# Kernel tuning notes

Hardware: AMD Instinct MI355X
Metric: run time of the kernel (lower is better)

## Reference

```python
import jax
import jax.numpy as jnp
from jax import lax
import numpy as np

D_MODEL = 1024
BATCH = 16
SEQ = 256
DEPTH = 2
DEC_BATCH = 2
DEC_SEQ = 4096
PAST_LEN = 512

GRID_W = 64
Q_BLOCK = 128
ROPE_THETA = 10000.0
EPS = 1e-6

GQA_HEADS = 8
GQA_KV_HEADS = 2
GQA_REP = GQA_HEADS // GQA_KV_HEADS
GQA_HEAD_DIM = 64
GQA_WIDTH = GQA_HEADS * GQA_HEAD_DIM
GQA_KV_WIDTH = GQA_KV_HEADS * GQA_HEAD_DIM
GLA_HEADS = 4
GLA_DK = 64
GLA_DV = 128
GLA_WIDTH = GLA_HEADS * GLA_DV
GLA_K_WIDTH = GLA_HEADS * GLA_DK
GLA_RANK = 16
GLA_NORMALIZER = 16.0
GLA_CHUNK = 64
MLA_HEADS = 4
MLA_Q_LORA = 256
MLA_KV_LORA = 256
MLA_NOPE_DIM = 64
MLA_ROPE_DIM = 32
MLA_V_DIM = 128
MLA_WIDTH = MLA_HEADS * MLA_V_DIM

IN_SPLITS = (GQA_WIDTH, GQA_KV_WIDTH, GQA_KV_WIDTH, GQA_WIDTH,
             GLA_K_WIDTH, GLA_K_WIDTH, GLA_WIDTH, GLA_WIDTH, GLA_RANK, GLA_RANK,
             MLA_Q_LORA, MLA_KV_LORA, MLA_ROPE_DIM, MLA_WIDTH,
             D_MODEL, D_MODEL, D_MODEL)
N_IN = sum(IN_SPLITS)


def rms_norm(x, g):
    xf = x.astype(jnp.float32)
    y = xf * lax.rsqrt(jnp.mean(xf * xf, axis=-1, keepdims=True) + EPS)
    return (y * g.astype(jnp.float32)).astype(x.dtype)


def rope_1d(x, pos):
    half = x.shape[-1] // 2
    freqs = ROPE_THETA ** (-jnp.arange(half, dtype=jnp.float32) / half)
    ang = pos[:, None] * freqs
    ang = ang.reshape((1, ang.shape[0]) + (1,) * (x.ndim - 3) + (half,))
    cos, sin = jnp.cos(ang), jnp.sin(ang)
    xf = x.astype(jnp.float32)
    x1, x2 = xf[..., :half], xf[..., half:]
    return jnp.concatenate([x1 * cos - x2 * sin, x1 * sin + x2 * cos], axis=-1).astype(x.dtype)


def axial_rope(x, row, col):
    h = x.shape[-1] // 2
    return jnp.concatenate([rope_1d(x[..., :h], row), rope_1d(x[..., h:], col)], axis=-1)


def block_attention(q, k, v):
    b, nq, g, r, dq = q.shape
    dv = v.shape[-1]
    scale = dq ** -0.5
    qb = q.reshape(b, nq // Q_BLOCK, Q_BLOCK, g, r, dq).swapaxes(0, 1)

    def one_block(qi):
        s = jnp.einsum('bqgrd,bkgd->bgrqk', qi, k).astype(jnp.float32) * scale
        p = jax.nn.softmax(s, axis=-1).astype(v.dtype)
        return jnp.einsum('bgrqk,bkgv->bqgrv', p, v)

    o = lax.map(one_block, qb)
    return o.swapaxes(0, 1).reshape(b, nq, g * r, dv)


def gla_chunked(q, k, v, log_a, s0):
    b, n, h, dk = q.shape
    dv = v.shape[-1]
    nc = n // GLA_CHUNK

    def chunks(t):
        return t.astype(jnp.float32).reshape((b, nc, GLA_CHUNK) + t.shape[2:]).swapaxes(0, 1)

    mask = jnp.tril(jnp.ones((GLA_CHUNK, GLA_CHUNK), dtype=bool))[None, :, :, None, None]

    def step(s, inp):
        qc, kc, vc, gc = inp
        cum = jnp.cumsum(gc, axis=1)
        last = cum[:, -1]
        o_inter = jnp.einsum('bchk,bhkv->bchv', qc * jnp.exp(cum), s)
        decay = jnp.exp(jnp.where(mask, cum[:, :, None] - cum[:, None, :], -jnp.inf))
        att = jnp.einsum('bihk,bjhk,bijhk->bhij', qc, kc, decay)
        o_intra = jnp.einsum('bhij,bjhv->bihv', att, vc)
        s_new = jnp.exp(last)[..., None] * s + jnp.einsum(
            'bjhk,bjhv->bhkv', kc * jnp.exp(last[:, None] - cum), vc)
        return s_new, o_inter + o_intra

    s_fin, o = lax.scan(step, s0.astype(jnp.float32), (chunks(q), chunks(k), chunks(v), chunks(log_a)))
    return o.swapaxes(0, 1).reshape(b, n, h, dv), s_fin


def gla_bidirectional(q, k, v, la_f, la_b, s0_f, s0_b):
    flip = lambda t: jnp.flip(t, axis=1)
    o_f, s_f = gla_chunked(q, k, v, la_f, s0_f)
    o_b, s_b = gla_chunked(flip(q), flip(k), flip(v), flip(la_b), s0_b)
    return o_f + flip(o_b), s_f, s_b


def modulation(cond, w, b):
    m = (jax.nn.silu(cond) @ w + b)[..., None, :]
    return jnp.split(m, 3, axis=-1)


def mixer(h, p, pos, cache):
    bsz, n, _ = h.shape
    z = h @ p['w_in']
    offs = [int(i) for i in np.cumsum(IN_SPLITS)[:-1]]
    (qa, ka, va, ga, qg, kg, vg, gg, rf, rb,
     qlat, kvlat, kr, gc, m1, m2, m3) = jnp.split(z, offs, axis=-1)
    is_ctx = cache is None

    qa = rms_norm(qa.reshape(bsz, n, GQA_KV_HEADS, GQA_REP, GQA_HEAD_DIM), p['g_q_norm'])
    ka = rms_norm(ka.reshape(bsz, n, GQA_KV_HEADS, GQA_HEAD_DIM), p['g_k_norm'])
    va = va.reshape(bsz, n, GQA_KV_HEADS, GQA_HEAD_DIM)
    if is_ctx:
        k_all, v_all = ka, va
    else:
        row, col = pos
        qa = axial_rope(qa, row, col)
        k_all = jnp.concatenate([cache['gqa_k'].astype(h.dtype), axial_rope(ka, row, col)], axis=1)
        v_all = jnp.concatenate([cache['gqa_v'].astype(h.dtype), va], axis=1)
    y_a = block_attention(qa, k_all, v_all).reshape(bsz, n, GQA_WIDTH)
    y_a = (y_a * jax.nn.silu(ga)) @ p['w_o_gqa']

    qg = qg.reshape(bsz, n, GLA_HEADS, GLA_DK) * (GLA_DK ** -0.5)
    kg = kg.reshape(bsz, n, GLA_HEADS, GLA_DK)
    vg = vg.reshape(bsz, n, GLA_HEADS, GLA_DV)
    la_f = jax.nn.log_sigmoid((rf @ p['w_gla_decay_fwd'] + p['b_gla_decay_fwd']).astype(jnp.float32))
    la_b = jax.nn.log_sigmoid((rb @ p['w_gla_decay_bwd'] + p['b_gla_decay_bwd']).astype(jnp.float32))
    la_f = la_f.reshape(bsz, n, GLA_HEADS, GLA_DK) / GLA_NORMALIZER
    la_b = la_b.reshape(bsz, n, GLA_HEADS, GLA_DK) / GLA_NORMALIZER
    if is_ctx:
        s0_f = jnp.zeros((bsz, GLA_HEADS, GLA_DK, GLA_DV), jnp.float32)
        s0_b = s0_f
    else:
        s0_f, s0_b = cache['gla_fwd'], cache['gla_bwd']
    o_g, s_f, s_b = gla_bidirectional(qg, kg, vg, la_f, la_b, s0_f, s0_b)
    o_g = rms_norm(o_g.astype(h.dtype), p['g_gla_out']).reshape(bsz, n, GLA_WIDTH)
    y_b = (o_g * jax.nn.silu(gg)) @ p['w_o_gla']

    cq = (rms_norm(qlat, p['g_mla_q']) @ p['w_mla_uq']).reshape(bsz, n, MLA_HEADS, MLA_NOPE_DIM + MLA_ROPE_DIM)
    q_nope, q_rope = cq[..., :MLA_NOPE_DIM], cq[..., MLA_NOPE_DIM:]
    ckv = rms_norm(kvlat, p['g_mla_kv'])
    if is_ctx:
        ckv_all, kr_all = ckv, kr
    else:
        q_rope = axial_rope(q_rope, row, col)
        kr_lat = axial_rope(kr[:, :, None, :], row, col)[:, :, 0]
        ckv_all = jnp.concatenate([cache['mla_ckv'].astype(h.dtype), ckv], axis=1)
        kr_all = jnp.concatenate([cache['mla_krope'].astype(h.dtype), kr_lat], axis=1)
    nk = ckv_all.shape[1]
    kv = (ckv_all @ p['w_mla_ukv']).reshape(bsz, nk, MLA_HEADS, MLA_NOPE_DIM + MLA_V_DIM)
    k_nope, v_c = kv[..., :MLA_NOPE_DIM], kv[..., MLA_NOPE_DIM:]
    k_c = jnp.concatenate(
        [k_nope, jnp.broadcast_to(kr_all[:, :, None, :], (bsz, nk, MLA_HEADS, MLA_ROPE_DIM))], axis=-1)
    q_c = jnp.concatenate([q_nope, q_rope], axis=-1)[:, :, :, None, :]
    y_c = block_attention(q_c, k_c, v_c).reshape(bsz, n, MLA_WIDTH)
    y_c = (y_c * jax.nn.silu(gc)) @ p['w_o_mla']

    merged = jax.nn.sigmoid(m1) * y_a + jax.nn.sigmoid(m2) * y_b + jax.nn.sigmoid(m3) * y_c
    out = merged @ p['w_out']
    ctx_tensors = (ka, va, ckv, kr, s_f, s_b) if is_ctx else None
    return out, ctx_tensors


def setup_inputs(seed: int = 0) -> dict:
    key = jax.random.key(seed)
    keys = iter(jax.random.split(key, 40))
    L, D = DEPTH, D_MODEL

    def nrm(shape, scale):
        return jax.random.normal(next(keys), shape, jnp.float32) * scale

    return {
        'x_prompt': nrm((BATCH, SEQ, D), 1.0),
        'x_sample': nrm((DEC_BATCH, DEC_SEQ, D), 1.0),
        'cache_gqa_k': nrm((DEC_BATCH, DEPTH, PAST_LEN, GQA_KV_HEADS, GQA_HEAD_DIM), 1.0),
        'cache_gqa_v': nrm((DEC_BATCH, DEPTH, PAST_LEN, GQA_KV_HEADS, GQA_HEAD_DIM), 1.0),
        'cache_mla_ckv': nrm((DEC_BATCH, DEPTH, PAST_LEN, MLA_KV_LORA), 1.0),
        'cache_mla_krope': nrm((DEC_BATCH, DEPTH, PAST_LEN, MLA_ROPE_DIM), 1.0),
        'state_gla_fwd': nrm((DEC_BATCH, DEPTH, GLA_HEADS, GLA_DK, GLA_DV), 0.5),
        'state_gla_bwd': nrm((DEC_BATCH, DEPTH, GLA_HEADS, GLA_DK, GLA_DV), 0.5),
        'c': nrm((DEC_BATCH, D), 1.0),
        'c_ctx': nrm((D,), 1.0),
        'w_mod': nrm((L, D, 3 * D), 0.5 * D ** -0.5),
        'b_mod': nrm((L, 3 * D), 0.02),
        'g_pre': 1.0 + nrm((L, D), 0.02),
        'g_post': 1.0 + nrm((L, D), 0.02),
        'w_in': nrm((L, D, N_IN), D ** -0.5),
        'g_q_norm': 1.0 + nrm((L, GQA_HEAD_DIM), 0.02),
        'g_k_norm': 1.0 + nrm((L, GQA_HEAD_DIM), 0.02),
        'w_gla_decay_fwd': nrm((L, GLA_RANK, GLA_K_WIDTH), GLA_RANK ** -0.5),
        'b_gla_decay_fwd': nrm((L, GLA_K_WIDTH), 0.1),
        'w_gla_decay_bwd': nrm((L, GLA_RANK, GLA_K_WIDTH), GLA_RANK ** -0.5),
        'b_gla_decay_bwd': nrm((L, GLA_K_WIDTH), 0.1),
        'g_gla_out': 1.0 + nrm((L, GLA_DV), 0.02),
        'g_mla_q': 1.0 + nrm((L, MLA_Q_LORA), 0.02),
        'g_mla_kv': 1.0 + nrm((L, MLA_KV_LORA), 0.02),
        'w_mla_uq': nrm((L, MLA_Q_LORA, MLA_HEADS * (MLA_NOPE_DIM + MLA_ROPE_DIM)), MLA_Q_LORA ** -0.5),
        'w_mla_ukv': nrm((L, MLA_KV_LORA, MLA_HEADS * (MLA_NOPE_DIM + MLA_V_DIM)), MLA_KV_LORA ** -0.5),
        'w_o_gqa': nrm((L, GQA_WIDTH, D), GQA_WIDTH ** -0.5),
        'w_o_gla': nrm((L, GLA_WIDTH, D), GLA_WIDTH ** -0.5),
        'w_o_mla': nrm((L, MLA_WIDTH, D), MLA_WIDTH ** -0.5),
        'w_out': nrm((L, D, D), D ** -0.5),
    }

# ... rest of the reference not shown
```

## Files before the change

kernel.hip:

```cpp
#include <hip/hip_runtime.h>
#include <hip/hip_cooperative_groups.h>
#include <cstdio>
namespace cg = cooperative_groups;

typedef unsigned short bfr;
typedef __attribute__((ext_vector_type(8))) short bf16x8;
typedef __attribute__((ext_vector_type(4))) float f32x4;
typedef __attribute__((ext_vector_type(4))) unsigned u32x4;
typedef __attribute__((ext_vector_type(2))) unsigned u32x2;

#define NROWS 12288
#define NCTX 4096
#define ZLD 6976
#define LDT 72
#define SMEM_SHORTS (4 * 128 * LDT)

#define C_QA 0
#define C_KA 512
#define C_VA 640
#define C_GA 768
#define C_QG 1280
#define C_KG 1536
#define C_VG 1792
#define C_GG 2304
// ... 1045 lines not shown
      int i = cc >> 3, c8 = cc & 7;
      const bfr* rb = (const bfr*)&n_v[ii];
#pragma unroll
      for (int e = 0; e < 8; e++) Vt[(c8 * 8 + e) * LDT + i] = rb[e];
    }
    __syncthreads();
    if (c + 1 < nc) prefetch(c + 1);
    f32x4 stn[4];
    const int i = 16 * wid + l15;
    const int tok = dir ? (N - 1 - (c * 64 + i)) : (c * 64 + i);
    bfr* og = OG + (long)(rowbase + tok) * 512 + h * 128 + vs0 + 4 * g;
#pragma unroll
    for (int vt = 0; vt < 4; vt++) {
      f32x4 oc = (f32x4){0.f, 0.f, 0.f, 0.f};
      stn[vt] = st[vt] * el;
#pragma unroll
      for (int kk = 0; kk < 2; kk++) {
        bf16x8 vf = *(const bf16x8*)(Vt + (16 * vt + l15) * LDT + kk * 32 + g * 8);
        bf16x8 sf = *(const bf16x8*)(St + (16 * vt + l15) * LDT + kk * 32 + g * 8);
        oc = mfma16(vf, *(bf16x8*)&c_at[kk], oc);
        oc = mfma16(sf, *(bf16x8*)&c_qe[kk], oc);
        stn[vt] = mfma16(vf, *(bf16x8*)&c_kl[kk], stn[vt]);
      }
      u32x2 ov;
      ov.x = pack2(oc[0], oc[1]);
      ov.y = pack2(oc[2], oc[3]);
      *(u32x2*)(og + 16 * vt) = ov;
    }
    __syncthreads();
#pragma unroll
    for (int vt = 0; vt < 4; vt++) {
      st[vt] = stn[vt];
#pragma unroll
      for (int r = 0; r < 4; r++) St[(16 * vt + 4 * g + r) * LDT + 16 * wid + l15] = f2bf(st[vt][r]);
    }
  }
  __syncthreads();
}

template <int VS>
__device__ __forceinline__ void gla_item(const Params& p, int l, int seq, int h, int dir, int vsl, bfr* sm) {
  constexpr int NVT = VS / 16;
  constexpr int NVL = VS / 32;
  const int tid = TIDX, lane = tid & 63, wid = tid >> 6, g = lane >> 4, l15 = lane & 15;
  bfr* Z = (bfr*)(p.ws + WS_Z);
  bfr* OG = (bfr*)(p.ws + WS_R1) + (long)dir * NROWS * 512;
  const bool lat = seq >= 16;
  const int b = seq - 16;
  const int N = lat ? 4096 : 256;
  const int rowbase = lat ? NCTX + b * 4096 : seq * 256;
  const int nc = N >> 6;
  const int vs0 = vsl * VS;
  bfr* Qr = sm;
  bfr* Kr = Qr + 64 * LDT;
  bfr* Qe = Kr + 64 * LDT;
  bfr* Ke = Qe + 64 * LDT;
  bfr* KlT = Ke + 64 * LDT;
  float* RF = (float*)(KlT + 64 * LDT);
  float* tot = RF + 64 * 16;
  float* lastv = tot + 256;
  bfr* Vt = (bfr*)(lastv + 64);
  bfr* St = Vt + VS * LDT;
  bfr* Att = Qr;
  const int ch = tid & 63;
  float wd[16];
  {
    const float* W = (dir ? p.in[19] : p.in[17]) + (long)l * 16 * 256 + h * 64 + ch;
#pragma unroll
    for (int r = 0; r < 16; r++) wd[r] = W[r * 256];
  }
  const float bias = (dir ? p.in[20] : p.in[18])[l * 256 + h * 64 + ch];

  f32x4 st[NVT];
  {
    const float* S0 = (dir ? p.in[7] : p.in[6]) + ((long)((b * 2 + l) * 4 + h)) * 8192 + (long)(16 * wid + l15) * 128 + vs0;
#pragma unroll
    for (int mv = 0; mv < NVT; mv++) {
      if (lat) {
        float4 a = *(const float4*)(S0 + 16 * mv + 4 * g);
        st[mv] = (f32x4){a.x, a.y, a.z, a.w};
      } else {
        st[mv] = (f32x4){0.f, 0.f, 0.f, 0.f};
      }
#pragma unroll
      for (int r = 0; r < 4; r++) St[(16 * mv + 4 * g + r) * LDT + 16 * wid + l15] = f2bf(st[mv][r]);
    }
  }
  u32x4 rq[2], rk[2], rv[NVL], rr;
  auto prefetch = [&](int c) {
#pragma unroll
    for (int ii = 0; ii < 2; ii++) {
      int cc = tid + 256 * ii;
      int i = cc >> 3, c8 = cc & 7;
      int tok = dir ? (N - 1 - (c * 64 + i)) : (c * 64 + i);
      const bfr* zr = Z + (long)(rowbase + tok) * ZLD;
      rq[ii] = *(const u32x4*)(zr + C_QG + h * 64 + c8 * 8);
      rk[ii] = *(const u32x4*)(zr + C_KG + h * 64 + c8 * 8);
    }
#pragma unroll
    for (int ii = 0; ii < NVL; ii++) {
      int cc = tid + 256 * ii;
      int i = cc / (VS / 8), c4 = cc % (VS / 8);
      int tok = dir ? (N - 1 - (c * 64 + i)) : (c * 64 + i);
      rv[ii] = *(const u32x4*)(Z + (long)(rowbase + tok) * ZLD + C_VG + h * 128 + vs0 + c4 * 8);
    }
    if (tid < 128) {
      int i = tid >> 1, hf = tid & 1;
      int tok = dir ? (N - 1 - (c * 64 + i)) : (c * 64 + i);
      rr = *(const u32x4*)(Z + (long)(rowbase + tok) * ZLD + (dir ? C_RB : C_RF) + hf * 8);
    }
  };
  prefetch(0);
  for (int c = 0; c < nc; c++) {
#pragma unroll
    for (int ii = 0; ii < 2; ii++) {
      int cc = tid + 256 * ii;
      *(u32x4*)(Qr + (cc >> 3) * LDT + (cc & 7) * 8) = rq[ii];
      *(u32x4*)(Kr + (cc >> 3) * LDT + (cc & 7) * 8) = rk[ii];
    }
#pragma unroll
    for (int ii = 0; ii < NVL; ii++) {
      int cc = tid + 256 * ii;
      int i = cc / (VS / 8), c4 = cc % (VS / 8);
      const bfr* rb = (const bfr*)&rv[ii];
#pragma unroll
      for (int e = 0; e < 8; e++) Vt[(c4 * 8 + e) * LDT + i] = rb[e];
    }
    if (tid < 128) {
      int i = tid >> 1, hf = tid & 1;
      float x[8];
      unpack8(rr, x);
#pragma unroll
      for (int e = 0; e < 8; e++) RF[i * 16 + hf * 8 + e] = x[e];
    }
    __syncthreads();
    if (c + 1 < nc) prefetch(c + 1);
    gla_chunk_prep(tid, wd, bias, Qr, Kr, Qe, Ke, KlT, RF, tot, lastv);
    f32x4 stn[NVT];
    {
      float el = __expf(lastv[16 * wid + l15]);
#pragma unroll
      for (int mv = 0; mv < NVT; mv++) {
        stn[mv] = st[mv] * el;
#pragma unroll
        for (int kk = 0; kk < 2; kk++) {
          bf16x8 va = *(const bf16x8*)(Vt + (16 * mv + l15) * LDT + kk * 32 + g * 8);
          bf16x8 kb = *(const bf16x8*)(KlT + (16 * wid + l15) * LDT + kk * 32 + g * 8);
          stn[mv] = mfma16(va, kb, stn[mv]);
        }
      }
      gla_att(wid, g, l15, Qe, Ke, Att);
    }
    __syncthreads();
    {
      bf16x8 aa[2], qa[2];
#pragma unroll
      for (int kk = 0; kk < 2; kk++) {
        aa[kk] = *(const bf16x8*)(Att + (16 * wid + l15) * LDT + kk * 32 + g * 8);
        qa[kk] = *(const bf16x8*)(Qe + (16 * wid + l15) * LDT + kk * 32 + g * 8);
      }
#pragma unroll
      for (int nv = 0; nv < NVT; nv++) {
        f32x4 oc = (f32x4){0.f, 0.f, 0.f, 0.f};
#pragma unroll
        for (int kk = 0; kk < 2; kk++) {
          bf16x8 vb = *(const bf16x8*)(Vt + (16 * nv + l15) * LDT + kk * 32 + g * 8);
          oc = mfma16(aa[kk], vb, oc);
          bf16x8 sb = *(const bf16x8*)(St + (16 * nv + l15) * LDT + kk * 32 + g * 8);
          oc = mfma16(qa[kk], sb, oc);
        }
#pragma unroll
        for (int r = 0; r < 4; r++) {
          int i = 16 * wid + 4 * g + r;
          int tok = dir ? (N - 1 - (c * 64 + i)) : (c * 64 + i);
          OG[(long)(rowbase + tok) * 512 + h * 128 + vs0 + 16 * nv + l15] = f2bf(oc[r]);
        }
      }
    }
    __syncthreads();
#pragma unroll
    for (int mv = 0; mv < NVT; mv++) {
      st[mv] = stn[mv];
#pragma unroll
      for (int r = 0; r < 4; r++) St[(16 * mv + 4 * g + r) * LDT + 16 * wid + l15] = f2bf(st[mv][r]);
    }
  }
  __syncthreads();
  if (!lat) {
    float* so = p.out + (dir ? O_SB : O_SF) + ((long)((seq * 2 + l) * 4 + h)) * 8192 + (long)(16 * wid + l15) * 128 + vs0;
#pragma unroll
    for (int mv = 0; mv < NVT; mv++)
      *(float4*)(so + 16 * mv + 4 * g) = make_float4(st[mv][0], st[mv][1], st[mv][2], st[mv][3]);
  }
}

__device__ __forceinline__ void phase_mla_up(const Params& p, int l, bfr* sm) {
  bfr* Z = (bfr*)(p.ws + WS_Z);
  const float* rope = (const float*)(p.ws + WS_ROPE);
  const int lane = TIDX & 63, wid = TIDX >> 6, wr = wid >> 1, wc = wid & 1;
  const int g = lane >> 4;
  for (int t = blockIdx.x; t < 288 + 624 + 1024; t += gridDim.x) {
    if (t >= 912) {
      int i = t - 912;
      gla_prep_item(p, l, i >> 9, (i >> 7) & 3, (i >> 6) & 1, i & 63, sm);
      continue;
    }
    f32x4 acc[4][4];
#pragma unroll
    for (int a = 0; a < 4; a++)
#pragma unroll
      for (int b = 0; b < 4; b++) acc[a][b] = (f32x4){0.f, 0.f, 0.f, 0.f};
    if (t < 288) {
      int tn = t % 3, tm = t / 3;
      gemm128k64<4, true>((const bfr*)(p.ws + WS_WUQ) + (long)tn * 128 * 256, 256, 128, Z + (long)tm * 128 * ZLD + C_QL, ZLD, 256,
                    acc, sm);
      bfr* CQ = (bfr*)(p.ws + WS_CQ);
      const float qs = 0.10206207261596577f * 1.4426950408889634f;
#pragma unroll
      for (int pi = 0; pi < 4; pi++) {
        int nb = tn * 128 + wr * 64 + pi * 16;
        int wb = nb % 96;
        bool ropet = wb >= 64;
        int part = (wb - 64) >> 4;
#pragma unroll
        for (int qi = 0; qi < 4; qi++) {
          int tok = tm * 128 + wc * 64 + qi * 16 + (lane & 15);
          float y[4] = {acc[pi][qi][0], acc[pi][qi][1], acc[pi][qi][2], acc[pi][qi][3]};
          if (ropet) {
            bool lat = tok >= NCTX;
            int tl = (tok - NCTX) & 4095;
            int pos = part ? (tl & 63) : (tl >> 6);
            bool hi = (g & 2) != 0;
            int i0 = (g & 1) * 4;
#pragma unroll
            for (int r = 0; r < 4; r++) {
              float yp = __shfl_xor(y[r], 32);
              float c = rope[2048 + pos * 8 + i0 + r], s = rope[2560 + pos * 8 + i0 + r];
              float yr = hi ? (yp * s + y[r] * c) : (y[r] * c - yp * s);
              y[r] = lat ? yr : y[r];
            }
          }
          u32x2 o;
          o.x = pack2(y[0] * qs, y[1] * qs);
          o.y = pack2(y[2] * qs, y[3] * qs);
          *(u32x2*)(CQ + (long)tok * 384 + nb + g * 4) = o;
        }
      }
    } else {
      int t2 = t - 288;
      int tn = t2 % 6, tm = t2 / 6;
      const bfr* Q;
      long ldq;
      long kbase, vbase;
      int nk, key0;
      if (tm < 32) {
        Q = Z + (long)tm * 128 * ZLD + C_KV;
        ldq = ZLD;
        int s = tm >> 1;
        key0 = (tm & 1) * 128;
        nk = 256;
        kbase = (long)s * (4 * 256 * 64);
        vbase = (long)s * 131072;
      } else {
        int r = (tm - 32) * 128;
        int b = r / 4608, within = r % 4608;
        key0 = within;
        nk = 4608;
        kbase = 16l * (4 * 256 * 64) + (long)b * (4 * 4608 * 64);
        vbase = 16l * 131072 + (long)b * (4 * 128 * 4608);
        if (within < 512) {
          Q = (const bfr*)(p.ws + WS_CKVC) + (long)(b * 512 + within) * 256;
          ldq = 256;
        } else {
          Q = Z + (long)(NCTX + b * 4096 + within - 512) * ZLD + C_KV;
          ldq = ZLD;
        }
      }
      gemm128k64<4, true>((const bfr*)(p.ws + WS_WUKV) + (long)tn * 128 * 256, 256, 128, Q, ldq, 256, acc, sm);
      bfr* KN = (bfr*)(p.ws + WS_KNOPE);
      bfr* VTC = (bfr*)(p.ws + WS_VTC);
#pragma unroll
      for (int pi = 0; pi < 4; pi++) {
        int n0 = tn * 128 + wr * 64 + pi * 16 + g * 4;
        int head = n0 / 192, w = n0 % 192;
#pragma unroll
        for (int qi = 0; qi < 4; qi++) {
          int key = key0 + wc * 64 + qi * 16 + (lane & 15);
          if (w < 64) {
            u32x2 o;
            o.x = pack2(acc[pi][qi][0], acc[pi][qi][1]);
            o.y = pack2(acc[pi][qi][2], acc[pi][qi][3]);
            *(u32x2*)(KN + kbase + ((long)head * nk + key) * 64 + w) = o;
          } else {
#pragma unroll
            for (int r = 0; r < 4; r++)
              VTC[vbase + ((long)head * 128 + (w - 64) + r) * nk + key] = f2bf(acc[pi][qi][r]);
          }
        }
      }
    }
  }
}

template <int DQ, int DV, bool MLA, int NQB>
__device__ __forceinline__ void attn_item(const Params& p, int seq, int head, int qoff, bfr* sm, int dry, int amode = 0) {
  constexpr int KLD = DQ + 8;
  constexpr int KSZ = 64 * KLD;
  constexpr int VSZ = DV * LDT;
  constexpr int BUF = KSZ + VSZ;
  constexpr int NKK = DQ / 32;
  constexpr int NDV = DV / 16;
  constexpr int NVL = DV / 32;
  const int tid = TIDX, lane = tid & 63, wid = tid >> 6, g = lane >> 4, l15 = lane & 15;
  bfr* Z = (bfr*)(p.ws + WS_Z);
  const bool lat = seq >= 16;
  const int b = seq - 16;
  const int nk = lat ? 4608 : 256;
  const int rowbase = lat ? NCTX + b * 4096 : seq * 256;
  const int nkt = nk >> 6;

  bf16x8 qf[NQB][NKK];
#pragma unroll
  for (int qb = 0; qb < NQB; qb++) {
    int qrow = rowbase + qoff + wid * (16 * NQB) + qb * 16 + l15;
    const bfr* qp = MLA ? ((const bfr*)(p.ws + WS_CQ) + (long)qrow * 384 + head * 96) : (Z + (long)qrow * ZLD + C_QA + head * 64);
#pragma unroll
    for (int kk = 0; kk < NKK; kk++) qf[qb][kk] = *(const bf16x8*)(qp + kk * 32 + g * 8);
  }

  u32x4 rk[2], rkr, rv[NVL];
  auto prefetch = [&](int kt) {
    int k0 = kt * 64;
    bool cache = lat && (k0 < 512);
    int tokrow0 = lat ? (NCTX + b * 4096 + k0 - 512) : (seq * 256 + k0);
    if (!MLA) {
      int kvh = head >> 2;
#pragma unroll
      for (int i = 0; i < 2; i++) {
        int c = tid + 256 * i;
        int kr_ = c >> 3, ch = c & 7;
        const bfr* src = cache ? ((const bfr*)(p.ws + WS_KCA) + (long)(b * 512 + k0 + kr_) * 128 + kvh * 64 + ch * 8)
                               : (Z + (long)(tokrow0 + kr_) * ZLD + C_KA + kvh * 64 + ch * 8);
        rk[i] = *(const u32x4*)src;
      }
      long vb = lat ? (16l * 32768 + (long)b * (2 * 64 * 4608)) : ((long)seq * 32768);
#pragma unroll
      for (int i = 0; i < NVL; i++) {
        int c = tid + 256 * i;
        int dv = c >> 3, ch = c & 7;
        rv[i] = *(const u32x4*)((const bfr*)(p.ws + WS_VTA) + vb + (long)(kvh * 64 + dv) * nk + k0 + ch * 8);
      }
    } else {
      long kb = lat ? (16l * (4 * 256 * 64) + (long)b * (4 * 4608 * 64)) : ((long)seq * (4 * 256 * 64));
#pragma unroll
      for (int i = 0; i < 2; i++) {
        int c = tid + 256 * i;
        int kr_ = c >> 3, ch = c & 7;
        rk[i] = *(const u32x4*)((const bfr*)(p.ws + WS_KNOPE) + kb + ((long)head * nk + k0 + kr_) * 64 + ch * 8);
      }
      {
        int kr_ = tid >> 2, ch = tid & 3;
        const bfr* src = cache ? ((const bfr*)(p.ws + WS_KRC) + (long)(b * 512 + k0 + kr_) * 32 + ch * 8)
                               : (Z + (long)(tokrow0 + kr_) * ZLD + C_KR + ch * 8);
        rkr = *(const u32x4*)src;
      }
      long vb = lat ? (16l * 131072 + (long)b * (4 * 128 * 4608)) : ((long)seq * 131072);
#pragma unroll
      for (int i = 0; i < NVL; i++) {
        int c = tid + 256 * i;
        int dv = c >> 3, ch = c & 7;
        rv[i] = *(const u32x4*)((const bfr*)(p.ws + WS_VTC) + vb + (long)(head * 128 + dv) * nk + k0 + ch * 8);
      }
    }
  };

  f32x4 o[NQB][NDV];
#pragma unroll
  for (int qb = 0; qb < NQB; qb++)
#pragma unroll
    for (int d = 0; d < NDV; d++) o[qb][d] = (f32x4){0.f, 0.f, 0.f, 0.f};
  float mrun[NQB];
  f32x4 lacc[NQB];
#pragma unroll
  for (int qb = 0; qb < NQB; qb++) { mrun[qb] = 0.f; lacc[qb] = (f32x4){0.f, 0.f, 0.f, 0.f}; }
  const bf16x8 ones = (bf16x8){(short)0x3F80, (short)0x3F80, (short)0x3F80, (short)0x3F80, (short)0x3F80, (short)0x3F80, (short)0x3F80, (short)0x3F80};

  prefetch(0);
  for (int kt = 0; kt < nkt; kt++) {
    bfr* Ks = sm + (kt & 1) * BUF;
    bfr* Vs = Ks + KSZ;
    if (amode != 1) {
#pragma unroll
    for (int i = 0; i < 2; i++) {
      int c = tid + 256 * i;
      *(u32x4*)(Ks + (c >> 3) * KLD + (c & 7) * 8) = rk[i];
    }
    if (MLA) *(u32x4*)(Ks + (tid >> 2) * KLD + 64 + (tid & 3) * 8) = rkr;
#pragma unroll
    for (int i = 0; i < NVL; i++) {
      int c = tid + 256 * i;
      *(u32x4*)(Vs + (c >> 3) * LDT + (c & 7) * 8) = rv[i];
    }
    }
    __syncthreads();
    if (kt + 1 < nkt && amode != 1) prefetch(kt + 1);
    if (amode == 2) continue;

    f32x4 s[NQB][4];
    bf16x8 kfr[4][NKK];
#pragma unroll
    for (int t = 0; t < 2; t++) {
      int krow = 32 * (t >> 1) + 8 * (l15 >> 2) + 4 * (t & 1) + (l15 & 3);
#pragma unroll
      for (int kk = 0; kk < NKK; kk++) kfr[t][kk] = *(const bf16x8*)(Ks + krow * KLD + kk * 32 + g * 8);
    }
#pragma unroll
    for (int t = 0; t < 4; t++) {
#pragma unroll
      for (int qb = 0; qb < NQB; qb++) s[qb][t] = (f32x4){-mrun[qb], -mrun[qb], -mrun[qb], -mrun[qb]};
      if (t + 2 < 4) {
        int krow = 32 * ((t + 2) >> 1) + 8 * (l15 >> 2) + 4 * ((t + 2) & 1) + (l15 & 3);
#pragma unroll
        for (int kk = 0; kk < NKK; kk++) kfr[t + 2][kk] = *(const bf16x8*)(Ks + krow * KLD + kk * 32 + g * 8);
      }
#pragma unroll
      for (int kk = 0; kk < NKK; kk++) {
#pragma unroll
        for (int qb = 0; qb < NQB; qb++) s[qb][t] = mfma16(kfr[t][kk], qf[qb][kk], s[qb][t]);
      }
    }
    bf16x8 vfr[4][2];
#pragma unroll
    for (int d = 0; d < 4; d++)
#pragma unroll
      for (int sx = 0; sx < 2; sx++) vfr[d][sx] = *(const bf16x8*)(Vs + (d * 16 + l15) * LDT + sx * 32 + g * 8);
    bf16x8 pf[NQB][2];
#pragma unroll
    for (int qb = 0; qb < NQB; qb++) {
      float mt = s[qb][0][0];
#pragma unroll
      for (int t = 0; t < 4; t++)
#pragma unroll
        for (int r = 0; r < 4; r++) mt = fmaxf(mt, s[qb][t][r]);
      const bool first = (kt == 0);
      if (first || __builtin_amdgcn_ballot_w64(mt > 8.f) != 0ull) {
        mt = fmaxf(mt, __shfl_xor(mt, 16));
        mt = fmaxf(mt, __shfl_xor(mt, 32));
        const bool need = first || mt > 8.f;
        const float dm = need ? mt : 0.f;
        const float alpha = first ? 1.f : __builtin_amdgcn_exp2f(-dm);
        mrun[qb] += dm;
        lacc[qb] *= alpha;
#pragma unroll
        for (int d = 0; d < NDV; d++) o[qb][d] *= alpha;
#pragma unroll
        for (int t = 0; t < 4; t++) s[qb][t] -= dm;
      }
#pragma unroll
      for (int t = 0; t < 4; t++)
#pragma unroll
        for (int r = 0; r < 4; r++) s[qb][t][r] = __builtin_amdgcn_exp2f(s[qb][t][r]);
#pragma unroll
      for (int sx = 0; sx < 2; sx++) {
        u32x4 u;
        u.x = pack2(s[qb][2 * sx][0], s[qb][2 * sx][1]);
        u.y = pack2(s[qb][2 * sx][2], s[qb][2 * sx][3]);
        u.z = pack2(s[qb][2 * sx + 1][0], s[qb][2 * sx + 1][1]);
        u.w = pack2(s[qb][2 * sx + 1][2], s[qb][2 * sx + 1][3]);
        pf[qb][sx] = *(bf16x8*)&u;
      }
    }
#pragma unroll
    for (int d = 0; d < NDV; d++) {
#pragma unroll
      for (int sx = 0; sx < 2; sx++) {
#pragma unroll
        for (int qb = 0; qb < NQB; qb++) o[qb][d] = mfma16(vfr[d & 3][sx], pf[qb][sx], o[qb][d]);
      }
      if (d + 4 < NDV) {
#pragma unroll
        for (int sx = 0; sx < 2; sx++)
          vfr[d & 3][sx] = *(const bf16x8*)(Vs + ((d + 4) * 16 + l15) * LDT + sx * 32 + g * 8);
      }
    }
#pragma unroll
    for (int sx = 0; sx < 2; sx++) {
#pragma unroll
      for (int qb = 0; qb < NQB; qb++) lacc[qb] = mfma16(ones, pf[qb][sx], lacc[qb]);
    }
  }
  __syncthreads();
#pragma unroll
  for (int qb = 0; qb < NQB; qb++) {
    float inv = 1.f / lacc[qb][0];
    int qrow = rowbase + qoff + wid * (16 * NQB) + qb * 16 + l15;
    bfr* gp = Z + (long)qrow * ZLD + (MLA ? C_GC : C_GA) + head * DV + g * 4;
#pragma unroll
    for (int d = 0; d < NDV; d++) {
      u32x2 gr = *(const u32x2*)(gp + d * 16);
      float y0 = o[qb][d][0] * inv * siluf(lo16(gr.x));
      float y1 = o[qb][d][1] * inv * siluf(hi16(gr.x));
      float y2 = o[qb][d][2] * inv * siluf(lo16(gr.y));
      float y3 = o[qb][d][3] * inv * siluf(hi16(gr.y));
      u32x2 ov;
      ov.x = pack2(y0, y1);
      ov.y = pack2(y2, y3);
      if (!dry) *(u32x2*)(gp + d * 16) = ov;
    }
  }
}

__device__ __forceinline__ void phase_mixers(const Params& p, int l, bfr* sm, int* s_item, int dry) {
  unsigned* ctr = (unsigned*)(p.ws + WS_CTR) + (2 + l + 2 * dry) * 128;
  auto cnt = [](int) { return 184; };
  int q = (int)xcc_id(), tried = 0;
  for (;;) {
    if (TIDX == 0) {
      unsigned first = atomicAdd(ctr + q * 16, 1u);
      *s_item = xq_take(ctr, q, tried, first, cnt);
    }
    __syncthreads();
    const int it = *s_item;
    __syncthreads();
    if (it < 0) break;
    const int x = it >> 20, j = it & 0xfffff;
    int kind, a0, a1, a2, a3 = 0;
    if (j < 4) {
      int idx = x * 4 + j;
      kind = 3; a0 = idx >> 4; a1 = (idx >> 2) & 3; a2 = (idx >> 1) & 1; a3 = idx & 1;
    } else if (j < 36) {
      kind = 1; a0 = 16 + (x >> 2); a1 = x & 3; a2 = (j - 4) * 128;
    } else if (j < 96) {
      int i = j - 36;
      kind = 2; a0 = 16 + (x >> 2); a1 = ((x >> 1) & 1) * 4 + (x & 1) * 2 + (i >> 5); a2 = (i & 31) * 128;
    } else if (j < 104) {
      int k = j - 96;
      int i = 60 + (k >> 1);
      kind = 4; a0 = 16 + (x >> 2); a1 = ((x >> 1) & 1) * 4 + (x & 1) * 2 + (i >> 5); a2 = (i & 31) * 128 + (k & 1) * 64;
    } else if (j < 136) {
      int i = j - 104;
      kind = 0; a0 = 2 * x + (i >> 4); a1 = (i >> 2) & 3; a2 = (i >> 1) & 1; a3 = i & 1;
    } else if (j < 152) {
      int i = j - 136;
      kind = 1; a0 = 2 * x + (i >> 3); a1 = (i >> 1) & 3; a2 = (i & 1) * 128;
    } else {
      int i = j - 152;
      kind = 2; a0 = 2 * x + (i >> 4); a1 = (i >> 1) & 7; a2 = (i & 1) * 128;
    }
#ifdef PROBE_MIXKIND
    if (dry && ((PROBE_MIXKIND == 1) != (kind == 0 || kind == 3))) continue;
#endif
    if (kind == 0) gla_item<64>(p, l, a0, a1, a2, a3, sm);
    else if (kind == 3) gla_chain_item(p, l, a0, a1, a2, a3, sm);
    else if (kind == 1) attn_item<96, 128, true, 2>(p, a0, a1, a2, sm, dry);
    else if (kind == 2) attn_item<64, 64, false, 2>(p, a0, a1, a2, sm, dry);
    else attn_item<64, 64, false, 1>(p, a0, a1, a2, sm, dry);
  }
}

__device__ __forceinline__ void phase_gla_out(const Params& p, int l) {
  const int lane = TIDX & 63;
  bfr* Z = (bfr*)(p.ws + WS_Z);
  const bfr* OF = (const bfr*)(p.ws + WS_R1);
  const bfr* OB = OF + (long)NROWS * 512;
  for (int row = blockIdx.x * 4 + (TIDX >> 6); row < NROWS; row += gridDim.x * 4) {
    float a[8], c[8], gt[8];
    unpack8(*(const u32x4*)(OF + (long)row * 512 + lane * 8), a);
    unpack8(*(const u32x4*)(OB + (long)row * 512 + lane * 8), c);
    bfr* gp = Z + (long)row * ZLD + C_GG + lane * 8;
    unpack8(*(const u32x4*)gp, gt);
    float ss = 0.f;
#pragma unroll
    for (int e = 0; e < 8; e++) {
      a[e] = bf2f(f2bf(a[e] + c[e]));
      ss += a[e] * a[e];
    }
    ss += __shfl_xor(ss, 1); ss += __shfl_xor(ss, 2); ss += __shfl_xor(ss, 4); ss += __shfl_xor(ss, 8);
    float rs = rsqrtf(ss * (1.f / 128.f) + 1e-6f);
    const float* gg = p.in[21] + l * 128 + (lane & 15) * 8;
#pragma unroll
    for (int e = 0; e < 8; e++) a[e] = a[e] * rs * gg[e] * siluf(gt[e]);
    *(u32x4*)gp = pack8(a);
  }
}

template <int NQ>
__device__ __forceinline__ void merge_tile(const Params& p, bfr* sm, int tn, int tok0) {
  constexpr int STG = 8192 + 2048 * NQ;
  bfr* Z = (bfr*)(p.ws + WS_Z);
  bfr* MG = (bfr*)(p.ws + WS_R1);
  const int tid = TIDX;
  const int lane = tid & 63, wid = tid >> 6, wr = wid >> 1, wc = wid & 1, g = lane >> 4, l15 = lane & 15;
  f32x4 totl[4][NQ];
#pragma unroll
  for (int a = 0; a < 4; a++)
#pragma unroll
    for (int b = 0; b < NQ; b++) totl[a][b] = (f32x4){0.f, 0.f, 0.f, 0.f};
#pragma unroll 1
  for (int seg = 0; seg < 3; seg++) {
    f32x4 acc[4][NQ];
#pragma unroll
    for (int a = 0; a < 4; a++)
#pragma unroll
      for (int b = 0; b < NQ; b++) acc[a][b] = (f32x4){0.f, 0.f, 0.f, 0.f};
    int ycol = seg == 0 ? C_GA : (seg == 1 ? C_GG : C_GC);
    int mcol = C_M1 + seg * 1024;
    const bfr* W = (const bfr*)(p.ws + WS_WOA + (unsigned long)seg * 1048576ul) + (long)tn * 128 * 512;
    gemm128k64<NQ, false, true>(W, 512, 128, Z + (long)tok0 * ZLD + ycol, ZLD, 512, acc, sm,
                                Z + (long)tok0 * ZLD + mcol + tn * 128, ZLD);
    const bfr* gt = sm;
#pragma unroll
    for (int pi = 0; pi < 4; pi++) {
      const int nl = wr * 64 + pi * 16 + g * 4;
#pragma unroll
      for (int qi = 0; qi < NQ; qi++) {
        const int tl = wc * 16 * NQ + qi * 16 + l15;
        u32x2 mr = *(const u32x2*)(gt + tl * 128 + (((nl >> 3) ^ (tl & 15)) * 8) + (nl & 4));
        totl[pi][qi][0] += sigmf(lo16(mr.x)) * acc[pi][qi][0];
        totl[pi][qi][1] += sigmf(hi16(mr.x)) * acc[pi][qi][1];
        totl[pi][qi][2] += sigmf(lo16(mr.y)) * acc[pi][qi][2];
        totl[pi][qi][3] += sigmf(hi16(mr.y)) * acc[pi][qi][3];
      }
    }
    __syncthreads();
  }
#pragma unroll
  for (int pi = 0; pi < 4; pi++)
#pragma unroll
    for (int qi = 0; qi < NQ; qi++) {
      u32x2 o;
      o.x = pack2(totl[pi][qi][0], totl[pi][qi][1]);
      o.y = pack2(totl[pi][qi][2], totl[pi][qi][3]);
      *(u32x2*)(sm + (wc * 16 * NQ + qi * 16 + l15) * 136 + wr * 64 + pi * 16 + g * 4) = o;
    }
  __syncthreads();
#pragma unroll
  for (int i = 0; i < 2 * NQ; i++) {
    int c = tid + 256 * i;
    int row = c >> 4, c16 = c & 15;
    *(u32x4*)(MG + (long)(tok0 + row) * 1024 + tn * 128 + c16 * 8) = *(const u32x4*)(sm + row * 136 + c16 * 8);
  }
  __syncthreads();
}

__device__ __forceinline__ void phase_merge(const Params& p, bfr* sm) {
  for (int t = blockIdx.x; t < 1024; t += gridDim.x) {
    if (t < 512) {
      merge_tile<4>(p, sm, t & 7, (t >> 3) * 128);
    } else {
      int u = t - 512;
      int full = 512 + (u >> 1);
      merge_tile<2>(p, sm, full & 7, (full >> 3) * 128 + (u & 1) * 64);
    }
  }
}

template <int NQ>
__device__ __forceinline__ void outproj_tile(const Params& p, bfr* sm, int tn, int tok0) {
  const bfr* MG = (const bfr*)(p.ws + WS_R1);
  float* OUT = (float*)(p.ws + WS_Z);
  const int tid = TIDX;
  const int lane = tid & 63, wid = tid >> 6, wr = wid >> 1, wc = wid & 1, g = lane >> 4, l15 = lane & 15;
  f32x4 acc[4][NQ];
#pragma unroll
  for (int a = 0; a < 4; a++)
#pragma unroll
    for (int b = 0; b < NQ; b++) acc[a][b] = (f32x4){0.f, 0.f, 0.f, 0.f};
  gemm128k64<NQ, true>((const bfr*)(p.ws + WS_WOUT) + (long)tn * 128 * 1024, 1024, 128, MG + (long)tok0 * 1024, 1024, 1024, acc, sm);
  float* smf = (float*)sm;
#pragma unroll
  for (int pi = 0; pi < 4; pi++)
#pragma unroll
    for (int qi = 0; qi < NQ; qi++)
      *(f32x4*)(smf + (wc * 16 * NQ + qi * 16 + l15) * 132 + wr * 64 + pi * 16 + g * 4) = acc[pi][qi];
  __syncthreads();
#pragma unroll
  for (int i = 0; i < 4 * NQ; i++) {
    int c = tid + 256 * i;
    int row = c >> 5, c16 = c & 31;
    *(f32x4*)(OUT + (long)(tok0 + row) * 1024 + tn * 128 + c16 * 4) = *(const f32x4*)(smf + row * 132 + c16 * 4);
  }
  __syncthreads();
}
__device__ __forceinline__ void phase_outproj(const Params& p, bfr* sm) {
  for (int t = blockIdx.x; t < 1024; t += gridDim.x) {
    if (t < 512) {
      outproj_tile<4>(p, sm, t & 7, (t >> 3) * 128);
    } else {
      int u = t - 512;
      int full = 512 + (u >> 1);
      outproj_tile<2>(p, sm, full & 7, (full >> 3) * 128 + (u & 1) * 64);
    }
  }
}

__device__ __forceinline__ void phase_post(const Params& p, int l) {
  const int lane = TIDX & 63;
  const float* mod = (const float*)(p.ws + WS_MOD);
  const float* OUT = (const float*)(p.ws + WS_Z);
  bfr* H = (bfr*)(p.ws + WS_R1);
  for (int row = blockIdx.x * 4 + (TIDX >> 6); row < NROWS; row += gridDim.x * 4) {
    const float* x = (l == 0) ? xrow(p, row) : (p.out + (long)row * 1024);
    const float* md = mod + (l * 3 + row_cond(row)) * 3072;
    float4 v[4];
    float ss = 0.f;
#pragma unroll
    for (int i = 0; i < 4; i++) {
      v[i] = *(const float4*)(OUT + (long)row * 1024 + i * 256 + lane * 4);
      ss += v[i].x * v[i].x + v[i].y * v[i].y + v[i].z * v[i].z + v[i].w * v[i].w;
    }
    ss = wave_sum(ss);
    float rs = rsqrtf(ss * (1.f / 1024.f) + 1e-6f);
    float ss2 = 0.f;
#pragma unroll
    for (int i = 0; i < 4; i++) {
      int n = i * 256 + lane * 4;
      float4 g = *(const float4*)(p.in[13] + l * 1024 + n);
      float4 gt = *(const float4*)(md + 2048 + n);
      float4 xv = *(const float4*)(x + n);
      v[i].x = xv.x + gt.x * (v[i].x * rs * g.x);
      v[i].y = xv.y + gt.y * (v[i].y * rs * g.y);
      v[i].z = xv.z + gt.z * (v[i].z * rs * g.z);
      v[i].w = xv.w + gt.w * (v[i].w * rs * g.w);
      *(float4*)(p.out + (long)row * 1024 + n) = v[i];
      ss2 += v[i].x * v[i].x + v[i].y * v[i].y + v[i].z * v[i].z + v[i].w * v[i].w;
    }
    if (l == 0) {
      ss2 = wave_sum(ss2);
      float rs2 = rsqrtf(ss2 * (1.f / 1024.f) + 1e-6f);
      const float* md1 = mod + (1 * 3 + row_cond(row)) * 3072;
#pragma unroll
      for (int i = 0; i < 4; i++) {
        int n = i * 256 + lane * 4;
        float4 g = *(const float4*)(p.in[12] + 1024 + n);
        float4 sh = *(const float4*)(md1 + n);
        float4 sc = *(const float4*)(md1 + 1024 + n);
        float h0 = v[i].x * rs2 * g.x * (1.f + sc.x) + sh.x;
        float h1 = v[i].y * rs2 * g.y * (1.f + sc.y) + sh.y;
        float h2 = v[i].z * rs2 * g.z * (1.f + sc.z) + sh.z;
        float h3 = v[i].w * rs2 * g.w * (1.f + sc.w) + sh.w;
        u32x2 o;
        o.x = pack2(h0, h1);
        o.y = pack2(h2, h3);
        *(u32x2*)(H + (long)row * 1024 + n) = o;
      }
    }
  }
}

__global__ void __launch_bounds__(256, 2) fwd_megakernel(Params p) {
  __shared__ __attribute__((aligned(16))) bfr sm[SMEM_SHORTS + 16];
  int* s_item_p = (int*)(sm + SMEM_SHORTS + 8);
  cg::grid_group grid = cg::this_grid();
  if (threadIdx.x == 0) { ((unsigned*)(sm + SMEM_SHORTS))[0] = 0u; ((unsigned*)(sm + SMEM_SHORTS))[1] = 0u; }
  __syncthreads();
  XcdBarrier xb = xcd_barrier_post((unsigned*)(p.ws + WS_BAR), (volatile LAS unsigned*)(sm + SMEM_SHORTS));
  if (p.ws == nullptr) grid.sync();
  (void)xb;
#define GSYNC1 do { XcdBarrier b_; b_.bar = (unsigned*)(p.ws + WS_BAR); b_.x = xb_xcc_id(); \
                    b_.st = (volatile LAS unsigned*)(sm + SMEM_SHORTS); xcd_barrier(b_); } while (0)
#ifdef PROBE_SYNC
#define GSYNC do { GSYNC1; GSYNC1; } while (0)
#else
#define GSYNC GSYNC1
#endif
#ifdef PROBE_PRE
  phase_s0(launder(p), sm);
  GSYNC;
  phase_s1(launder(p));
  wconv_phase(p, 0, sm);
  GSYNC;
  phase_prenorm0(launder(p));
  GSYNC;
#endif

#ifndef PH
#define PH 0xffff
#endif
#if PH & 1
  phase_s0(launder(p), sm);
#endif
  GSYNC;
#if PH & 2
  phase_s1(launder(p));
  wconv_phase(p, 0, sm);
#endif
  GSYNC;
#if PH & 4
  phase_prenorm0(launder(p));
#endif
  GSYNC;
  for (int l = 0; l < 2; l++) {
#if PH & 8
#ifdef PROBE_INPROJ
    phase_inproj(launder(p), l, sm, s_item_p, 6 + l);
    GSYNC;
#endif
    phase_inproj(launder(p), l, sm, s_item_p, l);
#endif
    GSYNC;
#if PH & 16
    phase_rowpost(launder(p), l);
#endif
    GSYNC;
#if PH & 32
#ifdef PROBE_MLAUP
    phase_mla_up(launder(p), l, sm);
    GSYNC;
#endif
    phase_mla_up(launder(p), l, sm);
#endif
    GSYNC;
#if PH & 64
#ifdef PROBE_MIX
    { int dry = 1; asm volatile("" : "+s"(dry)); phase_mixers(launder(p), l, sm, s_item_p, dry); }
    GSYNC;
#endif
    { int dry = 0; asm volatile("" : "+s"(dry)); phase_mixers(launder(p), l, sm, s_item_p, dry); }
#endif
    GSYNC;
#if PH & 128
    phase_gla_out(launder(p), l);
#endif
    GSYNC;
#if PH & 256
#ifdef PROBE_MERGE
    phase_merge(launder(p), sm);
    GSYNC;
#endif
    phase_merge(launder(p), sm);
#endif
    GSYNC;
#if PH & 512
#ifdef PROBE_MERGE
    phase_outproj(launder(p), sm);
    GSYNC;
#endif
    phase_outproj(launder(p), sm);
#endif
    GSYNC;
#if PH & 1024
    phase_post(launder(p), l);
    if (l == 0) wconv_phase(p, 1, sm);
#endif
    GSYNC;
  }
}

extern "C" void kernel_launch(void* const* d_in, const int* in_sizes, int n_in, void* d_out, int out_size, void* d_ws,
                              size_t ws_size, hipStream_t stream) {
  static int grid_blocks = 0;
  if (!grid_blocks) {
    int dev = 0, cus = 0, per_cu = 0;
    hipGetDevice(&dev);
    hipDeviceGetAttribute(&cus, hipDeviceAttributeMultiprocessorCount, dev);
    hipOccupancyMaxActiveBlocksPerMultiprocessor(&per_cu, fwd_megakernel, 256, 0);
    if (per_cu > 2) per_cu = 2;
    if (per_cu < 1) per_cu = 1;
    grid_blocks = cus * per_cu;
// ... 11 lines not shown
```

Measured before the change: 1.446 ms.

## Use direct global-to-LDS loads for MLA attention and two-tile prefetch for GQA

For the MLA attention path, K/V tiles are now loaded straight into LDS with swizzled layouts instead of being staged through registers. Reads use XOR-swizzled addresses to avoid bank conflicts. The GQA paths instead prefetch two 64-key tiles per barrier, halving synchronisations at the cost of more registers and LDS. The aim is to cut register pressure and LDS-store overhead in the attention inner loop. The probe-only amode parameter is removed.

```diff
diff --git a/kernel.hip b/kernel.hip
--- a/kernel.hip
+++ b/kernel.hip
@@ -1371,17 +1371,26 @@
   }
 }
 
-template <int DQ, int DV, bool MLA, int NQB>
-__device__ __forceinline__ void attn_item(const Params& p, int seq, int head, int qoff, bfr* sm, int dry, int amode = 0) {
+template <int DQ, int DV, bool MLA, int NQB, bool DMA, int TP>
+__device__ __forceinline__ void attn_item(const Params& p, int seq, int head, int qoff, bfr* sm, int dry) {
   constexpr int KLD = DQ + 8;
-  constexpr int KSZ = 64 * KLD;
-  constexpr int VSZ = DV * LDT;
+  constexpr int KSZ = DMA ? 6144 : 64 * KLD;
+  constexpr int VSZ = DMA ? 8192 : DV * LDT;
   constexpr int BUF = KSZ + VSZ;
   constexpr int NKK = DQ / 32;
   constexpr int NDV = DV / 16;
   constexpr int NVL = DV / 32;
   const int tid = TIDX, lane = tid & 63, wid = tid >> 6, g = lane >> 4, l15 = lane & 15;
   bfr* Z = (bfr*)(p.ws + WS_Z);
+  const int sK = 2 * (l15 >> 2) + ((l15 >> 1) & 1), sR = ((l15 >> 3) & 1) * 2, sV = l15 >> 1;
+  auto kaddr = [&](const bfr* Ks, int krow, int kk) -> const bfr* {
+    if (DMA) return (kk < 2) ? (Ks + krow * 64 + (((kk * 4 + g) ^ sK) * 8)) : (Ks + 4096 + krow * 32 + ((g ^ sR) * 8));
+    return Ks + krow * KLD + kk * 32 + g * 8;
+  };
+  auto vaddr = [&](const bfr* Vs, int d, int sx) -> const bfr* {
+    if (DMA) return Vs + (d * 16 + l15) * 64 + (((sx * 4 + g) ^ sV) * 8);
+    return Vs + (d * 16 + l15) * LDT + sx * 32 + g * 8;
+  };
   const bool lat = seq >= 16;
   const int b = seq - 16;
   const int nk = lat ? 4608 : 256;
@@ -1397,9 +1406,11 @@
     for (int kk = 0; kk < NKK; kk++) qf[qb][kk] = *(const bf16x8*)(qp + kk * 32 + g * 8);
   }
 
-  u32x4 rk[2], rkr, rv[NVL];
-  auto prefetch = [&](int kt) {
-    int k0 = kt * 64;
+  u32x4 rk[TP][2], rkr[TP], rv[TP][NVL];
+  auto prefetch = [&](int pi) {
+#pragma unroll
+   for (int u = 0; u < TP; u++) {
+    int k0 = (pi * TP + u) * 64;
     bool cache = lat && (k0 < 512);
     int tokrow0 = lat ? (NCTX + b * 4096 + k0 - 512) : (seq * 256 + k0);
     if (!MLA) {
@@ -1410,14 +1421,14 @@
         int kr_ = c >> 3, ch = c & 7;
         const bfr* src = cache ? ((const bfr*)(p.ws + WS_KCA) + (long)(b * 512 + k0 + kr_) * 128 + kvh * 64 + ch * 8)
                                : (Z + (long)(tokrow0 + kr_) * ZLD + C_KA + kvh * 64 + ch * 8);
-        rk[i] = *(const u32x4*)src;
+        rk[u][i] = *(const u32x4*)src;
       }
       long vb = lat ? (16l * 32768 + (long)b * (2 * 64 * 4608)) : ((long)seq * 32768);
 #pragma unroll
       for (int i = 0; i < NVL; i++) {
         int c = tid + 256 * i;
         int dv = c >> 3, ch = c & 7;
-        rv[i] = *(const u32x4*)((const bfr*)(p.ws + WS_VTA) + vb + (long)(kvh * 64 + dv) * nk + k0 + ch * 8);
+        rv[u][i] = *(const u32x4*)((const bfr*)(p.ws + WS_VTA) + vb + (long)(kvh * 64 + dv) * nk + k0 + ch * 8);
       }
     } else {
       long kb = lat ? (16l * (4 * 256 * 64) + (long)b * (4 * 4608 * 64)) : ((long)seq * (4 * 256 * 64));
@@ -1425,22 +1436,23 @@
       for (int i = 0; i < 2; i++) {
         int c = tid + 256 * i;
         int kr_ = c >> 3, ch = c & 7;
-        rk[i] = *(const u32x4*)((const bfr*)(p.ws + WS_KNOPE) + kb + ((long)head * nk + k0 + kr_) * 64 + ch * 8);
+        rk[u][i] = *(const u32x4*)((const bfr*)(p.ws + WS_KNOPE) + kb + ((long)head * nk + k0 + kr_) * 64 + ch * 8);
       }
       {
         int kr_ = tid >> 2, ch = tid & 3;
         const bfr* src = cache ? ((const bfr*)(p.ws + WS_KRC) + (long)(b * 512 + k0 + kr_) * 32 + ch * 8)
                                : (Z + (long)(tokrow0 + kr_) * ZLD + C_KR + ch * 8);
-        rkr = *(const u32x4*)src;
+        rkr[u] = *(const u32x4*)src;
       }
       long vb = lat ? (16l * 131072 + (long)b * (4 * 128 * 4608)) : ((long)seq * 131072);
 #pragma unroll
       for (int i = 0; i < NVL; i++) {
         int c = tid + 256 * i;
         int dv = c >> 3, ch = c & 7;
-        rv[i] = *(const u32x4*)((const bfr*)(p.ws + WS_VTC) + vb + (long)(head * 128 + dv) * nk + k0 + ch * 8);
-      }
-    }
+        rv[u][i] = *(const u32x4*)((const bfr*)(p.ws + WS_VTC) + vb + (long)(head * 128 + dv) * nk + k0 + ch * 8);
+      }
+    }
+   }
   };
 
   f32x4 o[NQB][NDV];
@@ -1454,26 +1466,64 @@
   for (int qb = 0; qb < NQB; qb++) { mrun[qb] = 0.f; lacc[qb] = (f32x4){0.f, 0.f, 0.f, 0.f}; }
   const bf16x8 ones = (bf16x8){(short)0x3F80, (short)0x3F80, (short)0x3F80, (short)0x3F80, (short)0x3F80, (short)0x3F80, (short)0x3F80, (short)0x3F80};
 
-  prefetch(0);
-  for (int kt = 0; kt < nkt; kt++) {
-    bfr* Ks = sm + (kt & 1) * BUF;
-    bfr* Vs = Ks + KSZ;
-    if (amode != 1) {
-#pragma unroll
-    for (int i = 0; i < 2; i++) {
-      int c = tid + 256 * i;
-      *(u32x4*)(Ks + (c >> 3) * KLD + (c & 7) * 8) = rk[i];
-    }
-    if (MLA) *(u32x4*)(Ks + (tid >> 2) * KLD + 64 + (tid & 3) * 8) = rkr;
-#pragma unroll
-    for (int i = 0; i < NVL; i++) {
-      int c = tid + 256 * i;
-      *(u32x4*)(Vs + (c >> 3) * LDT + (c & 7) * 8) = rv[i];
-    }
-    }
-    __syncthreads();
-    if (kt + 1 < nkt && amode != 1) prefetch(kt + 1);
-    if (amode == 2) continue;
+  auto dma_issue = [&](int kt, bfr* stg) {
+    const int k0 = kt * 64;
+    const bool cache = lat && (k0 < 512);
+    const int tokrow0 = lat ? (NCTX + b * 4096 + k0 - 512) : (seq * 256 + k0);
+    const long kb = lat ? (16l * (4 * 256 * 64) + (long)b * (4 * 4608 * 64)) : ((long)seq * (4 * 256 * 64));
+    const long vb = lat ? (16l * 131072 + (long)b * (4 * 128 * 4608)) : ((long)seq * 131072);
+    {
+      const int c = (tid & 7) ^ (((tid >> 6) & 3) * 2 + ((tid >> 4) & 1));
+#pragma unroll
+      for (int i = 0; i < 2; i++)
+        glds16((const bfr*)(p.ws + WS_KNOPE) + kb + ((long)head * nk + k0 + i * 32 + (tid >> 3)) * 64 + c * 8, stg + i * 2048 + tid * 8);
+    }
+    {
+      const int row = tid >> 2, c = (tid & 3) ^ (((tid >> 6) & 1) * 2);
+      const bfr* src = cache ? ((const bfr*)(p.ws + WS_KRC) + (long)(b * 512 + k0 + row) * 32 + c * 8)
+                             : (Z + (long)(tokrow0 + row) * ZLD + C_KR + c * 8);
+      glds16(src, stg + 4096 + tid * 8);
+    }
+    {
+      const int c = (tid & 7) ^ ((tid >> 4) & 7);
+#pragma unroll
+      for (int i = 0; i < 4; i++)
+        glds16((const bfr*)(p.ws + WS_VTC) + vb + (long)(head * 128 + i * 32 + (tid >> 3)) * nk + k0 + c * 8, stg + 6144 + i * 2048 + tid * 8);
+    }
+  };
+  if (DMA) dma_issue(0, sm); else prefetch(0);
+  const int np = nkt / TP;
+  for (int pi = 0; pi < np; pi++) {
+    bfr* base = sm + (pi & 1) * (TP * BUF);
+    if (DMA) {
+      asm volatile("s_waitcnt vmcnt(0)" ::: "memory");
+      __syncthreads();
+      if (pi + 1 < np) dma_issue(pi + 1, sm + ((pi + 1) & 1) * BUF);
+    } else {
+#pragma unroll
+      for (int u = 0; u < TP; u++) {
+        bfr* Ks = base + u * BUF;
+        bfr* Vs = Ks + KSZ;
+#pragma unroll
+        for (int i = 0; i < 2; i++) {
+          int c = tid + 256 * i;
+          *(u32x4*)(Ks + (c >> 3) * KLD + (c & 7) * 8) = rk[u][i];
+        }
+        if (MLA) *(u32x4*)(Ks + (tid >> 2) * KLD + 64 + (tid & 3) * 8) = rkr[u];
+#pragma unroll
+        for (int i = 0; i < NVL; i++) {
+          int c = tid + 256 * i;
+          *(u32x4*)(Vs + (c >> 3) * LDT + (c & 7) * 8) = rv[u][i];
+        }
+      }
+      __syncthreads();
+      if (pi + 1 < np) prefetch(pi + 1);
+    }
+#pragma unroll
+   for (int u = 0; u < TP; u++) {
+    const bfr* Ks = base + u * BUF;
+    const bfr* Vs = Ks + KSZ;
+    const int kt = pi * TP + u;
 
     f32x4 s[NQB][4];
     bf16x8 kfr[4][NKK];
@@ -1481,7 +1531,7 @@
     for (int t = 0; t < 2; t++) {
       int krow = 32 * (t >> 1) + 8 * (l15 >> 2) + 4 * (t & 1) + (l15 & 3);
 #pragma unroll
-      for (int kk = 0; kk < NKK; kk++) kfr[t][kk] = *(const bf16x8*)(Ks + krow * KLD + kk * 32 + g * 8);
+      for (int kk = 0; kk < NKK; kk++) kfr[t][kk] = *(const bf16x8*)kaddr(Ks, krow, kk);
     }
 #pragma unroll
     for (int t = 0; t < 4; t++) {
@@ -1490,7 +1540,7 @@
       if (t + 2 < 4) {
         int krow = 32 * ((t + 2) >> 1) + 8 * (l15 >> 2) + 4 * ((t + 2) & 1) + (l15 & 3);
 #pragma unroll
-        for (int kk = 0; kk < NKK; kk++) kfr[t + 2][kk] = *(const bf16x8*)(Ks + krow * KLD + kk * 32 + g * 8);
+        for (int kk = 0; kk < NKK; kk++) kfr[t + 2][kk] = *(const bf16x8*)kaddr(Ks, krow, kk);
       }
 #pragma unroll
       for (int kk = 0; kk < NKK; kk++) {
@@ -1502,7 +1552,7 @@
 #pragma unroll
     for (int d = 0; d < 4; d++)
 #pragma unroll
-      for (int sx = 0; sx < 2; sx++) vfr[d][sx] = *(const bf16x8*)(Vs + (d * 16 + l15) * LDT + sx * 32 + g * 8);
+      for (int sx = 0; sx < 2; sx++) vfr[d][sx] = *(const bf16x8*)vaddr(Vs, d, sx);
     bf16x8 pf[NQB][2];
 #pragma unroll
     for (int qb = 0; qb < NQB; qb++) {
@@ -1549,7 +1599,7 @@
       if (d + 4 < NDV) {
 #pragma unroll
         for (int sx = 0; sx < 2; sx++)
-          vfr[d & 3][sx] = *(const bf16x8*)(Vs + ((d + 4) * 16 + l15) * LDT + sx * 32 + g * 8);
+          vfr[d & 3][sx] = *(const bf16x8*)vaddr(Vs, d + 4, sx);
       }
     }
 #pragma unroll
@@ -1557,6 +1607,7 @@
 #pragma unroll
       for (int qb = 0; qb < NQB; qb++) lacc[qb] = mfma16(ones, pf[qb][sx], lacc[qb]);
     }
+   }
   }
   __syncthreads();
 #pragma unroll
@@ -1621,9 +1672,9 @@
 #endif
     if (kind == 0) gla_item<64>(p, l, a0, a1, a2, a3, sm);
     else if (kind == 3) gla_chain_item(p, l, a0, a1, a2, a3, sm);
-    else if (kind == 1) attn_item<96, 128, true, 2>(p, a0, a1, a2, sm, dry);
-    else if (kind == 2) attn_item<64, 64, false, 2>(p, a0, a1, a2, sm, dry);
-    else attn_item<64, 64, false, 1>(p, a0, a1, a2, sm, dry);
+    else if (kind == 1) attn_item<96, 128, true, 2, true, 1>(p, a0, a1, a2, sm, dry);
+    else if (kind == 2) attn_item<64, 64, false, 2, false, 2>(p, a0, a1, a2, sm, dry);
+    else attn_item<64, 64, false, 1, false, 2>(p, a0, a1, a2, sm, dry);
   }
 }
 
```

Measured after the change: 1.420 ms. Within noise of the previous version (-1.8%).
